# Performance work log

Hardware: AMD Instinct MI355X
Metric: run time of the kernel (lower is better)

Reference implementation:

```python
"""Hybrid bidirectional encoder layer (DEPTH layers, parallel head groups).

Per layer (sandwich RMSNorm around every sub-layer, macaron FFN pair):
  h = x + 1/2 * Post1(SwiGLU_1(Pre1(x)))
  h = h + Post2(W_out[ Norm_A(NA(.)) | Norm_B(SG(.)) | Norm_M(MemXAttn(.)) ])
  h = h + 1/2 * Post3(SwiGLU_2(Pre3(h)))
  h = FinalNorm(h)
All three token mixers read the same normalised input through ONE combined
input projection whose columns are partitioned among the head groups:
  A: 2-D neighbourhood attention on the (ROWS x GRID_W) token grid, window
     min(8, ROWS) x 16 clamped at borders, learned per-head 2-D relative bias.
  B: chunked gMLP spatial gating, u * (W_s LN(v) + b), chunks of 128 positions,
     full (bidirectional) 128x128 W_s per group.
  M: cross-attention (4 heads) into 256 memory tokens.
Inputs: x (BATCH, SEQ, D_MODEL), mem (BATCH, 256, D_MODEL), per-layer weights
stacked along a leading DEPTH axis. Output: (BATCH, SEQ, D_MODEL).
"""
import jax, jax.numpy as jnp
from jax import lax

D_MODEL = 2048
BATCH = 4
SEQ = 4096
DEPTH = 1

GRID_W = 64
N_MEM = 256
HEAD_DIM = 128
NA_HEADS = 8
NA_WIN_ROWS = 8
NA_WIN_COLS = 16
SG_GROUPS = 4
SG_CHUNK = 128
MEM_HEADS = 4
D_NA = NA_HEADS * HEAD_DIM
D_SG = SG_GROUPS * HEAD_DIM
D_MEM = MEM_HEADS * HEAD_DIM
D_MIX = D_NA + D_SG + D_MEM
D_IN = 3 * D_NA + 2 * D_SG + D_MEM
D_FF = 5632
EPS = 1e-6
NEG_INF = -1e30


def _rmsnorm(x, g):
    xf = x.astype(jnp.float32)
    y = xf * lax.rsqrt(jnp.mean(xf * xf, axis=-1, keepdims=True) + EPS)
    return (y * g.astype(jnp.float32)).astype(x.dtype)


def _layernorm(x, g, b):
    xf = x.astype(jnp.float32)
    mu = jnp.mean(xf, axis=-1, keepdims=True)
    var = jnp.mean(jnp.square(xf - mu), axis=-1, keepdims=True)
    y = (xf - mu) * lax.rsqrt(var + EPS)
    return (y * g.astype(jnp.float32) + b.astype(jnp.float32)).astype(x.dtype)


def _swiglu(x, w_gate_up, w_down):
    gu = x @ w_gate_up
    g, u = jnp.split(gu, 2, axis=-1)
    return (jax.nn.silu(g) * u) @ w_down


def _neighbourhood_attention(q, k, v, rpb):
    B, T, H, Dh = q.shape
    rows = T // GRID_W
    kh = min(NA_WIN_ROWS, rows)
    qg = q.reshape(B, rows, GRID_W, H, Dh)
    kg = k.reshape(B, rows, GRID_W, H, Dh)
    vg = v.reshape(B, rows, GRID_W, H, Dh)
    r = jnp.arange(rows)
    row_start = jnp.clip(r - kh // 2, 0, rows - kh)
    key_rows = row_start[:, None] + jnp.arange(kh)[None, :]
    k_blk = kg[:, key_rows]
    v_blk = vg[:, key_rows]
    c = jnp.arange(GRID_W)
    col_start = jnp.clip(c - NA_WIN_COLS // 2, 0, GRID_W - NA_WIN_COLS)
    col_in = (c[None, :] >= col_start[:, None]) & (c[None, :] < col_start[:, None] + NA_WIN_COLS)
    dr = key_rows - r[:, None]
    dc = jnp.clip(c[None, :] - c[:, None], -(NA_WIN_COLS - 1), NA_WIN_COLS - 1)
    bias = rpb[:, dr[:, None, :, None] + (NA_WIN_ROWS - 1),
               dc[None, :, None, :] + (NA_WIN_COLS - 1)]
    scale = Dh ** -0.5
    s = jnp.einsum('brqhd,brikhd->bhrqik', qg, k_blk).astype(jnp.float32) * scale
    s = s + bias[None].astype(jnp.float32)
    s = jnp.where(col_in[None, None, None, :, None, :], s, NEG_INF)
    p = jax.nn.softmax(s.reshape(B, H, rows, GRID_W, kh * GRID_W), axis=-1)
    p = p.reshape(B, H, rows, GRID_W, kh, GRID_W).astype(v.dtype)
    o = jnp.einsum('bhrqik,brikhd->brqhd', p, v_blk)
    return o.reshape(B, T, H * Dh)


def _spatial_gating(z, ln_g, ln_b, w_s, b_s):
    B, T, _ = z.shape
    n = T // SG_CHUNK
    u, vv = jnp.split(z, 2, axis=-1)
    vv = vv.reshape(B, n, SG_CHUNK, SG_GROUPS, HEAD_DIM)
    vv = _layernorm(vv, ln_g, ln_b)
    mixed = jnp.einsum('gpq,bnqgc->bnpgc', w_s, vv) + b_s.T[None, None, :, :, None]
    return u * mixed.reshape(B, T, D_SG)


def _memory_attention(q, mem_n, w_mem_kv):
    B, M, _ = mem_n.shape
    kv = mem_n @ w_mem_kv
    km, vm = jnp.split(kv, 2, axis=-1)
    km = km.reshape(B, M, MEM_HEADS, HEAD_DIM)
    vm = vm.reshape(B, M, MEM_HEADS, HEAD_DIM)
    s = jnp.einsum('bthd,bmhd->bhtm', q, km).astype(jnp.float32) * (HEAD_DIM ** -0.5)
    p = jax.nn.softmax(s, axis=-1).astype(vm.dtype)
    o = jnp.einsum('bhtm,bmhd->bthd', p, vm)
    return o.reshape(q.shape[0], q.shape[1], D_MEM)


def _mixer(xn, mem_n, w_in, w_mem_kv, na_rpb, sg_ln_gain, sg_ln_bias, sg_w_spatial,
           sg_b_spatial, out_norm_na, out_norm_sg, out_norm_mem, w_out):
    B, T, _ = xn.shape
    proj = xn @ w_in
    q_na, k_na, v_na, z_sg, q_mem = jnp.split(
        proj, [D_NA, 2 * D_NA, 3 * D_NA, 3 * D_NA + 2 * D_SG], axis=-1)
    shp = (B, T, NA_HEADS, HEAD_DIM)
    y_na = _neighbourhood_attention(q_na.reshape(shp), k_na.reshape(shp), v_na.reshape(shp), na_rpb)
    y_sg = _spatial_gating(jax.nn.gelu(z_sg), sg_ln_gain, sg_ln_bias, sg_w_spatial, sg_b_spatial)
    y_mem = _memory_attention(q_mem.reshape(B, T, MEM_HEADS, HEAD_DIM), mem_n, w_mem_kv)
    y = jnp.concatenate([_rmsnorm(y_na, out_norm_na),
                         _rmsnorm(y_sg, out_norm_sg),
                         _rmsnorm(y_mem, out_norm_mem)], axis=-1)
    return y @ w_out


def setup_inputs(seed: int = 0) -> dict:
    key = jax.random.key(seed)
    ks = jax.random.split(key, 32)
    L = DEPTH

    def nrm(k, shape, scale):
        return jax.random.normal(k, shape, jnp.float32) * scale

    def gain(k, shape):
        return 1.0 + 0.05 * jax.random.normal(k, shape, jnp.float32)

    return {
        "x": nrm(ks[0], (BATCH, SEQ, D_MODEL), 1.0),
        "mem": nrm(ks[1], (BATCH, N_MEM, D_MODEL), 1.0),
        "ffn1_norm_pre": gain(ks[2], (L, D_MODEL)),
        "ffn1_w_gate_up": nrm(ks[3], (L, D_MODEL, 2 * D_FF), D_MODEL ** -0.5),
        "ffn1_w_down": nrm(ks[4], (L, D_FF, D_MODEL), D_FF ** -0.5),
        "ffn1_norm_post": gain(ks[5], (L, D_MODEL)),
        "mix_norm_pre": gain(ks[6], (L, D_MODEL)),
        "mem_norm": gain(ks[7], (L, D_MODEL)),
        "w_in": nrm(ks[8], (L, D_MODEL, D_IN), D_MODEL ** -0.5),
        "w_mem_kv": nrm(ks[9], (L, D_MODEL, 2 * D_MEM), D_MODEL ** -0.5),
        "na_rpb": nrm(ks[10], (L, NA_HEADS, 2 * NA_WIN_ROWS - 1, 2 * NA_WIN_COLS - 1), 0.1),
        "sg_ln_gain": gain(ks[11], (L, SG_GROUPS, HEAD_DIM)),
        "sg_ln_bias": nrm(ks[12], (L, SG_GROUPS, HEAD_DIM), 0.02),
        "sg_w_spatial": nrm(ks[13], (L, SG_GROUPS, SG_CHUNK, SG_CHUNK), SG_CHUNK ** -0.5),
        "sg_b_spatial": nrm(ks[14], (L, SG_GROUPS, SG_CHUNK), 0.02),
        "out_norm_na": gain(ks[15], (L, D_NA)),
        "out_norm_sg": gain(ks[16], (L, D_SG)),
        "out_norm_mem": gain(ks[17], (L, D_MEM)),
        "w_out": nrm(ks[18], (L, D_MIX, D_MODEL), D_MIX ** -0.5),
        "mix_norm_post": gain(ks[19], (L, D_MODEL)),
        "ffn2_norm_pre": gain(ks[20], (L, D_MODEL)),
        "ffn2_w_gate_up": nrm(ks[21], (L, D_MODEL, 2 * D_FF), D_MODEL ** -0.5),
        "ffn2_w_down": nrm(ks[22], (L, D_FF, D_MODEL), D_FF ** -0.5),
        "ffn2_norm_post": gain(ks[23], (L, D_MODEL)),
        "final_norm": gain(ks[24], (L, D_MODEL)),
    }


def reference(x, mem, ffn1_norm_pre, ffn1_w_gate_up, ffn1_w_down, ffn1_norm_post,
              mix_norm_pre, mem_norm, w_in, w_mem_kv, na_rpb, sg_ln_gain, sg_ln_bias,
              sg_w_spatial, sg_b_spatial, out_norm_na, out_norm_sg, out_norm_mem, w_out,
              mix_norm_post, ffn2_norm_pre, ffn2_w_gate_up, ffn2_w_down, ffn2_norm_post,
              final_norm):
    h = x
    for l in range(DEPTH):
        f = _swiglu(_rmsnorm(h, ffn1_norm_pre[l]), ffn1_w_gate_up[l], ffn1_w_down[l])
        h = h + 0.5 * _rmsnorm(f, ffn1_norm_post[l])
        xn = _rmsnorm(h, mix_norm_pre[l])
        mem_n = _rmsnorm(mem, mem_norm[l])
        m = _mixer(xn, mem_n, w_in[l], w_mem_kv[l], na_rpb[l], sg_ln_gain[l], sg_ln_bias[l],
                   sg_w_spatial[l], sg_b_spatial[l], out_norm_na[l], out_norm_sg[l],
                   out_norm_mem[l], w_out[l])
        h = h + _rmsnorm(m, mix_norm_post[l])
        f = _swiglu(_rmsnorm(h, ffn2_norm_pre[l]), ffn2_w_gate_up[l], ffn2_w_down[l])
        h = h + 0.5 * _rmsnorm(f, ffn2_norm_post[l])
        h = _rmsnorm(h, final_norm[l])
    return h
```

## Files before the change

### kernel.hip

```cpp
#include <hip/hip_runtime.h>
#include <hip/hip_cooperative_groups.h>
#include <cstdio>
namespace cg = cooperative_groups;

#ifndef MULTI_LAUNCH
#define MULTI_LAUNCH 0
#endif
#ifndef NAIVE_GEMM
#define NAIVE_GEMM 0
#endif
#ifndef NAIVE_P5
#define NAIVE_P5 0
#endif

#ifndef PROBE_PH
#define PROBE_PH (-1)
#define PROBE_N 0
#endif

#ifndef P5_REP_PRE
#define P5_REP_PRE 1
#define P5_REP_NA 1
#define P5_REP_MEM 1
#define P5_REP_SG 1
// ... 259 lines not shown
#pragma unroll
            for (int j = 0; j < 2; ++j) { g[i][j] = (f32x4){0.f, 0.f, 0.f, 0.f}; u[i][j] = (f32x4){0.f, 0.f, 0.f, 0.f}; }
        const bf16_t* ap = A + (size_t)(row0 + fr) * K + fq * 8; const bf16_t* bp = Wt + (size_t)(wrow + fr) * K + fq * 8;
        for (int k = 0; k < K; k += 32) {
            bf16x8 a[4], bg[2], bu[2];
#pragma unroll
            for (int i = 0; i < 4; ++i) a[i] = *(const bf16x8*)(ap + (size_t)i * 16 * K + k);
#pragma unroll
            for (int j = 0; j < 2; ++j) { bg[j] = *(const bf16x8*)(bp + (size_t)j * 16 * K + k); bu[j] = *(const bf16x8*)(bp + (size_t)(128 + j * 16) * K + k); }
#pragma unroll
            for (int i = 0; i < 4; ++i)
#pragma unroll
                for (int j = 0; j < 2; ++j) { g[i][j] = mfma16(bg[j], a[i], g[i][j]); u[i][j] = mfma16(bu[j], a[i], u[i][j]); }
        }
#pragma unroll
        for (int i = 0; i < 4; ++i)
#pragma unroll
            for (int j = 0; j < 2; ++j) {
                u32x2 w; w.x = pk2(silu_mul(g[i][j].x, u[i][j].x), silu_mul(g[i][j].y, u[i][j].y)); w.y = pk2(silu_mul(g[i][j].z, u[i][j].z), silu_mul(g[i][j].w, u[i][j].w));
                *(u32x2*)(H + (size_t)(row0 + i * 16 + fr) * DFF + h0 + j * 16 + fq * 4) = w;
            }
    }
}

__device__ __forceinline__ void transpose_item(const float* W, int K, int N, bf16_t* WT, int kb, int nbd, int src0, LAS float* scr, int lane) {
    const int k0 = kb * 64;
#pragma unroll 4
    for (int i = 0; i < 16; ++i) {
        const int kk = 4 * i + (lane >> 4);
        const f32x4 v = *(const f32x4*)(W + (size_t)(k0 + kk) * N + src0 + (lane & 15) * 4);
        LAS float* s = scr + kk * 65 + (lane & 15) * 4; s[0] = v.x; s[1] = v.y; s[2] = v.z; s[3] = v.w;
    }
    const int c = lane & 7;
#pragma unroll
    for (int jj = 0; jj < 8; ++jj) {
        const int n = (lane >> 3) + 8 * jj; const LAS float* s = scr + (8 * c) * 65 + n;
        u32x4 o; o.x = pk2(s[0], s[65]); o.y = pk2(s[2 * 65], s[3 * 65]); o.z = pk2(s[4 * 65], s[5 * 65]); o.w = pk2(s[6 * 65], s[7 * 65]);
        *(u32x4*)(WT + (size_t)(nbd * 64 + n) * K + k0 + 8 * c) = o;
    }
}
__device__ __forceinline__ int map_gu(int nb) { const int j = nb >> 2, part = nb & 3; return part < 2 ? 128 * j + 64 * part : DFF + 128 * j + 64 * (part - 2); }
__device__ __forceinline__ int map_win(int nb) { const int n = nb * 64; return n < 2048 ? n : n < 2560 ? n + 1024 : n < 3072 ? n + 1536 : n < 4096 ? n - 1024 : n - 512; }

__device__ __forceinline__ void norm_row_bf16(const float* xr, const float* g, bf16_t* o, int lane) {
    f32x4 v[8]; float s = 0.f;
#pragma unroll
    for (int j = 0; j < 8; ++j) { v[j] = *(const f32x4*)(xr + 256 * j + 4 * lane); s += (v[j].x * v[j].x + v[j].y * v[j].y) + (v[j].z * v[j].z + v[j].w * v[j].w); }
    const float rs = rsqrtf(wave_sum(s) * (1.0f / DM) + EPS);
#pragma unroll
    for (int j = 0; j < 8; ++j) { const f32x4 gv = *(const f32x4*)(g + 256 * j + 4 * lane);
        u32x2 w; w.x = pk2(v[j].x * rs * gv.x, v[j].y * rs * gv.y); w.y = pk2(v[j].z * rs * gv.z, v[j].w * rs * gv.w);
        *(u32x2*)(o + 256 * j + 4 * lane) = w; }
}
template <bool FINAL>
__device__ __forceinline__ void resid_row(const bf16_t* f, const float* hin, float* hout, const float* gpost, float alpha, const float* gnext, bf16_t* xn, float* fin, int lane) {
    f32x4 v[8]; float s = 0.f;
#pragma unroll
    for (int j = 0; j < 8; ++j) { const u32x2 w = *(const u32x2*)(f + 256 * j + 4 * lane); v[j] = (f32x4){bflo(w.x), bfhi(w.x), bflo(w.y), bfhi(w.y)};
        s += (v[j].x * v[j].x + v[j].y * v[j].y) + (v[j].z * v[j].z + v[j].w * v[j].w); }
    const float rs = rsqrtf(wave_sum(s) * (1.0f / DM) + EPS) * alpha;
    float s2 = 0.f;
#pragma unroll
    for (int j = 0; j < 8; ++j) { const f32x4 gv = *(const f32x4*)(gpost + 256 * j + 4 * lane); const f32x4 hv = *(const f32x4*)(hin + 256 * j + 4 * lane);
        v[j] = hv + v[j] * rs * gv; s2 += (v[j].x * v[j].x + v[j].y * v[j].y) + (v[j].z * v[j].z + v[j].w * v[j].w);
        if (!FINAL) *(f32x4*)(hout + 256 * j + 4 * lane) = v[j]; }
    const float rs2 = rsqrtf(wave_sum(s2) * (1.0f / DM) + EPS);
#pragma unroll
    for (int j = 0; j < 8; ++j) { const f32x4 gv = *(const f32x4*)(gnext + 256 * j + 4 * lane); const f32x4 o = v[j] * rs2 * gv;
        if (FINAL) *(f32x4*)(fin + 256 * j + 4 * lane) = o;
        else { u32x2 w; w.x = pk2(o.x, o.y); w.y = pk2(o.z, o.w); *(u32x2*)(xn + 256 * j + 4 * lane) = w; } }
}
__device__ __forceinline__ void rescale_row(bf16_t* y, const float* gna, const float* gsg, const float* gmem, int lane) {
    u32x4 w[4]; float ss[4];
#pragma unroll
    for (int j = 0; j < 4; ++j) { w[j] = *(const u32x4*)(y + 512 * j + 8 * lane);
        const float a0 = bflo(w[j].x), a1 = bfhi(w[j].x), a2 = bflo(w[j].y), a3 = bfhi(w[j].y), a4 = bflo(w[j].z), a5 = bfhi(w[j].z), a6 = bflo(w[j].w), a7 = bfhi(w[j].w);
        ss[j] = (a0 * a0 + a1 * a1) + (a2 * a2 + a3 * a3) + (a4 * a4 + a5 * a5) + (a6 * a6 + a7 * a7); }
    const float rna = rsqrtf(wave_sum(ss[0] + ss[1]) * (1.0f / 1024) + EPS), rsg = rsqrtf(wave_sum(ss[2]) * (1.0f / 512) + EPS), rme = rsqrtf(wave_sum(ss[3]) * (1.0f / 512) + EPS);
#pragma unroll
    for (int j = 0; j < 4; ++j) {
        const float* g = (j < 2 ? gna + 512 * j : j == 2 ? gsg : gmem) + 8 * lane; const float r = j < 2 ? rna : j == 2 ? rsg : rme;
        const f32x4 g0 = *(const f32x4*)g, g1 = *(const f32x4*)(g + 4);
        u32x4 o; o.x = pk2(bflo(w[j].x) * r * g0.x, bfhi(w[j].x) * r * g0.y); o.y = pk2(bflo(w[j].y) * r * g0.z, bfhi(w[j].y) * r * g0.w);
        o.z = pk2(bflo(w[j].z) * r * g1.x, bfhi(w[j].z) * r * g1.y); o.w = pk2(bflo(w[j].w) * r * g1.z, bfhi(w[j].w) * r * g1.w);
        *(u32x4*)(y + 512 * j + 8 * lane) = o; }
}

struct Ptrs {
    const float* in[25]; float* out; unsigned char* ws;
};
constexpr int VVT_LD = 136, KSTR = 272, KT_BYTES = 69632, VSTR_NA = 144, VSTR_MEM = 272, RPB_OFF = 143360;
static_assert(KT_BYTES + 512 * VSTR_NA <= RPB_OFF && KT_BYTES + 256 * VSTR_MEM <= RPB_OFF && 512 * VVT_LD * 2 <= RPB_OFF && RPB_OFF + 8 * 465 * 4 <= LDS_BYTES, "P5 LDS map");

template <bool NA>
__device__ __forceinline__ void attn_row(f32x4 (&o)[8], float& m, float& l, const bf16x8 (&qf)[4], const LAS unsigned char* kp, const LAS unsigned char* vp, const int vstr,
                                         const LAS float* br, const int qc, const int kc0  ) {
    bf16x8 kf[2][4];
#pragma unroll
    for (int a = 0; a < 2; ++a)
#pragma unroll
        for (int dc = 0; dc < 4; ++dc) kf[a][dc] = *(const LAS bf16x8*)(kp + a * 16 * KSTR + dc * 64);
    u32x2 vlo[8], vhi[8];
#pragma unroll
    for (int d = 0; d < 8; ++d) { vlo[d] = *(const LAS u32x2*)(vp + d * 16 * vstr); vhi[d] = *(const LAS u32x2*)(vp + d * 16 * vstr + 32); }
    f32x4 s0 = (f32x4){0.f, 0.f, 0.f, 0.f}, s1 = (f32x4){0.f, 0.f, 0.f, 0.f};
#pragma unroll
    for (int dc = 0; dc < 4; ++dc) { s0 = mfma16(kf[0][dc], qf[dc], s0); s1 = mfma16(kf[1][dc], qf[dc], s1); }
    if (NA) {
        const int cs = min(max(qc - 8, 0), 48);
#pragma unroll
        for (int e = 0; e < 4; ++e) {
            const int k0 = kc0 + e, k1 = kc0 + 16 + e;
            s0[e] = (k0 >= cs && k0 < cs + 16) ? s0[e] + br[min(max(k0 - qc, -15), 15) + 15] : -1.0e30f;
            s1[e] = (k1 >= cs && k1 < cs + 16) ? s1[e] + br[min(max(k1 - qc, -15), 15) + 15] : -1.0e30f;
        }
    }
    float mx = fmaxf(fmaxf(fmaxf(s0.x, s0.y), fmaxf(s0.z, s0.w)), fmaxf(fmaxf(s1.x, s1.y), fmaxf(s1.z, s1.w)));
    mx = fmaxf(mx, __shfl_xor(mx, 16)); mx = fmaxf(mx, __shfl_xor(mx, 32));
    const float mn = fmaxf(m, mx), alpha = fexp2(m - mn); m = mn;
#pragma unroll
    for (int e = 0; e < 4; ++e) { s0[e] = fexp2(s0[e] - mn); s1[e] = fexp2(s1[e] - mn); }
    l = l * alpha + ((s0.x + s0.y) + (s0.z + s0.w)) + ((s1.x + s1.y) + (s1.z + s1.w));
    u32x4 pw; pw.x = pk2(s0.x, s0.y); pw.y = pk2(s0.z, s0.w); pw.z = pk2(s1.x, s1.y); pw.w = pk2(s1.z, s1.w);
    const bf16x8 pb = __builtin_bit_cast(bf16x8, pw);
#pragma unroll
    for (int d = 0; d < 8; ++d) {
        u32x4 vw; vw.x = vlo[d].x; vw.y = vlo[d].y; vw.z = vhi[d].x; vw.w = vhi[d].y;
        o[d] = mfma16(__builtin_bit_cast(bf16x8, vw), pb, o[d] * alpha);
    }
}
__device__ __forceinline__ void attn_init(f32x4 (&o)[8], float& m, float& l) {
#pragma unroll
    for (int d = 0; d < 8; ++d) o[d] = (f32x4){0.f, 0.f, 0.f, 0.f};
    m = -3.0e38f; l = 0.f;
}
__device__ __forceinline__ void attn_finish(const f32x4 (&o)[8], float l, bf16_t* yp) {
    l += __shfl_xor(l, 16); l += __shfl_xor(l, 32);
    const float inv = frcp(l);
#pragma unroll
    for (int d = 0; d < 8; ++d) { u32x2 w; w.x = pk2(o[d].x * inv, o[d].y * inv); w.y = pk2(o[d].z * inv, o[d].w * inv); *(u32x2*)(yp + d * 16) = w; }
}
#define P5_LAUNDER() int tid = tid_in; asm volatile("" : "+v"(tid)); const int lane = tid & 63, fr = lane & 15, fq = lane >> 4
__device__ __forceinline__ void p5_unit(const Ptrs& P, LAS unsigned char* lds, int unit, int tid_in, int wave) {
    const bf16_t* proj = (const bf16_t*)(P.ws + WS_PROJ); const bf16_t* vt = (const bf16_t*)(P.ws + WS_VT);
    const bf16_t* km = (const bf16_t*)(P.ws + WS_KM); const bf16_t* vmt = (const bf16_t*)(P.ws + WS_VMT);
    const bf16_t* wsb = (const bf16_t*)(P.ws + WS_WSB);
    bf16_t* Y = (bf16_t*)(P.ws + WS_XN);
    const int b = unit >> 6, r = unit & 63, tok0 = b * SEQ + r * 64;
    const int rs = min(max(r - 4, 0), 56);
    LAS float* rpb = (LAS float*)(lds + RPB_OFF);
    LAS bf16_t* vvt = (LAS bf16_t*)lds;
    __syncthreads();
    for (int i = tid_in; i < 8 * 15 * 31; i += 512) rpb[i] = P.in[10][i] * LOG2E;
    for (int rep = 0; rep < P5_REP_PRE; ++rep) {
        P5_LAUNDER(); (void)fr; (void)fq;
        const int g = wave & 3, q = (wave >> 2) * 64 + lane, ctok = b * SEQ + (r >> 1) * 128;
        const bf16_t* vs = vt + (size_t)(1024 + g * 128) * VT_LD + ctok + q;
        float s = 0.f, ss = 0.f;
#pragma unroll 16
        for (int c = 0; c < 128; ++c) { const float x = bf1(vs[(size_t)c * VT_LD]); s += x; ss += x * x; }
        const float mu = s * (1.0f / 128), var = fmaxf(ss * (1.0f / 128) - mu * mu, 0.f), rstd = rsqrtf(var + EPS);
        const float* lg = P.in[11] + g * 128; const float* lb = P.in[12] + g * 128;
#pragma unroll 16
        for (int c = 0; c < 128; ++c) { const float x = bf1(vs[(size_t)c * VT_LD]); const float yv = (x - mu) * rstd * lg[c] + lb[c];
            vvt[(g * 128 + c) * VVT_LD + q] = (bf16_t)(pk2(yv, 0.f) & 0xffffu); }
    }
    __syncthreads();
    for (int rep = 0; rep < P5_REP_SG; ++rep) {
        P5_LAUNDER();
        const int g = wave & 3, half = wave >> 2;
#pragma unroll 1
        for (int pb = 0; pb < 2; ++pb) {
            const int pl = half * 32 + pb * 16 + fr, pp = (r & 1) * 64 + pl;
            f32x4 acc[8];
#pragma unroll
            for (int c = 0; c < 8; ++c) acc[c] = (f32x4){0.f, 0.f, 0.f, 0.f};
#pragma unroll
            for (int qc = 0; qc < 4; ++qc) {
                const bf16x8 wf = *(const bf16x8*)(wsb + (size_t)(g * 128 + pp) * 128 + qc * 32 + fq * 8);
#pragma unroll
                for (int c = 0; c < 8; ++c) {
                    const bf16x8 af = *(const LAS bf16x8*)(vvt + (g * 128 + c * 16 + fr) * VVT_LD + qc * 32 + fq * 8);
                    acc[c] = mfma16(af, wf, acc[c]);
                }
            }
            const float bs = P.in[14][g * 128 + pp];
            const bf16_t* up = proj + ((size_t)tok0 + pl) * PROJ_LD + 2048 + g * 128 + fq * 4;
            bf16_t* yp = Y + ((size_t)tok0 + pl) * DM + 1024 + g * 128 + fq * 4;
#pragma unroll
            for (int c = 0; c < 8; ++c) { const u32x2 uw = *(const u32x2*)(up + c * 16);
                u32x2 w; w.x = pk2(bflo(uw.x) * (acc[c].x + bs), bfhi(uw.x) * (acc[c].y + bs)); w.y = pk2(bflo(uw.y) * (acc[c].z + bs), bfhi(uw.y) * (acc[c].w + bs));
                *(u32x2*)(yp + c * 16) = w; }
        }
    }
    for (int rep = 0; rep < P5_REP_NA; ++rep) {
        P5_LAUNDER();
        const int hh = wave & 3, qp = wave >> 2, qbA = 2 * qp, qbB = 2 * qp + 1;
        const int w0A = qp == 0 ? 0 : 24, w0B = qp == 0 ? 8 : 32;
        const unsigned kgo = (unsigned)((tid >> 6) * PROJ_LD + (tid & 63) * 8) * 2u, vgo = (unsigned)((tid >> 3) * VT_LD + (tid & 7) * 8) * 2u;
        const unsigned klo = (unsigned)((((tid >> 4) & 3) * 64 + (tid >> 6)) * KSTR + (tid & 15) * 16), vlo = (unsigned)((tid >> 3) * VSTR_NA + (tid & 7) * 16);
#pragma unroll 1
        for (int hg = 0; hg < 2; ++hg) {
            const int h = hg * 4 + hh;
            bf16x8 qfA[4], qfB[4];
            { const bf16_t* qa = proj + ((size_t)tok0 + qbA * 16 + fr) * PROJ_LD + h * 128 + fq * 8; const bf16_t* qb_ = qa + (size_t)16 * PROJ_LD;
#pragma unroll
              for (int dc = 0; dc < 4; ++dc) { qfA[dc] = *(const bf16x8*)(qa + dc * 32); qfB[dc] = *(const bf16x8*)(qb_ + dc * 32); } }
            f32x4 oA[8], oB[8]; float mA, lA, mB, lB; attn_init(oA, mA, lA); attn_init(oB, mB, lB);
#pragma unroll 1
            for (int i = 0; i < 8; ++i) {
                const size_t ktok = (size_t)b * SEQ + (rs + i) * 64;
                const char* kg = (const char*)(proj + ktok * PROJ_LD + 1024 + hg * 512); const char* vg = (const char*)(vt + (size_t)(hg * 512) * VT_LD + ktok);
                u32x4 tk[8];
#pragma unroll
                for (int j = 0; j < 8; ++j) tk[j] = *(const u32x4*)(kg + (size_t)j * (8 * PROJ_LD * 2) + kgo);
                __syncthreads();
#pragma unroll
                for (int j = 0; j < 8; ++j) *(LAS u32x4*)(lds + klo + j * (8 * KSTR)) = tk[j];
                __builtin_amdgcn_sched_barrier(0);
#pragma unroll
                for (int j = 0; j < 8; ++j) tk[j] = *(const u32x4*)(vg + (size_t)j * (64 * VT_LD * 2) + vgo);
#pragma unroll
                for (int j = 0; j < 8; ++j) *(LAS u32x4*)(lds + KT_BYTES + vlo + j * (64 * VSTR_NA)) = tk[j];
                __syncthreads();
                const LAS float* br = rpb + h * 465 + (rs - r + 7 + i) * 31;
                attn_row<true>(oA, mA, lA, qfA, lds + (hh * 64 + w0A + fr) * KSTR + fq * 16, lds + KT_BYTES + (hh * 128 + fr) * VSTR_NA + (w0A + fq * 4) * 2, VSTR_NA, br, qbA * 16 + fr, w0A + fq * 4);
                __builtin_amdgcn_sched_barrier(0);
                attn_row<true>(oB, mB, lB, qfB, lds + (hh * 64 + w0B + fr) * KSTR + fq * 16, lds + KT_BYTES + (hh * 128 + fr) * VSTR_NA + (w0B + fq * 4) * 2, VSTR_NA, br, qbB * 16 + fr, w0B + fq * 4);
                __builtin_amdgcn_sched_barrier(0);
            }
            attn_finish(oA, lA, Y + ((size_t)tok0 + qbA * 16 + fr) * DM + h * 128 + fq * 4);
            attn_finish(oB, lB, Y + ((size_t)tok0 + qbB * 16 + fr) * DM + h * 128 + fq * 4);
        }
    }
    for (int rep = 0; rep < P5_REP_MEM; ++rep) {
        P5_LAUNDER();
        const int hh = wave & 1, qb = wave >> 1;
        const unsigned kgo = (unsigned)((tid >> 5) * 512 + (tid & 31) * 8) * 2u, vgo = (unsigned)((tid >> 4) * 1024 + (tid & 15) * 8) * 2u;
        const unsigned klo = (unsigned)((((tid >> 4) & 1) * 128 + (tid >> 5)) * KSTR + (tid & 15) * 16), vlo = (unsigned)((tid >> 4) * VSTR_MEM + (tid & 15) * 16);
#pragma unroll 1
        for (int hp = 0; hp < 2; ++hp) {
            const int hm = hp * 2 + hh;
            bf16x8 qf[4];
            { const bf16_t* qa = proj + ((size_t)tok0 + qb * 16 + fr) * PROJ_LD + 2560 + hm * 128 + fq * 8;
#pragma unroll
              for (int dc = 0; dc < 4; ++dc) qf[dc] = *(const bf16x8*)(qa + dc * 32); }
            f32x4 o[8]; float m, l; attn_init(o, m, l);
#pragma unroll 1
            for (int kh = 0; kh < 2; ++kh) {
                const char* kg = (const char*)(km + (size_t)(b * 256 + kh * 128) * 512 + hp * 256); const char* vg = (const char*)(vmt + (size_t)(hp * 256) * 1024 + b * 256 + kh * 128);
                u32x4 tk[8];
#pragma unroll
                for (int j = 0; j < 8; ++j) tk[j] = *(const u32x4*)(kg + (size_t)j * (16 * 512 * 2) + kgo);
                __syncthreads();
#pragma unroll
                for (int j = 0; j < 8; ++j) *(LAS u32x4*)(lds + klo + j * (16 * KSTR)) = tk[j];
                __builtin_amdgcn_sched_barrier(0);
#pragma unroll
                for (int j = 0; j < 8; ++j) tk[j] = *(const u32x4*)(vg + (size_t)j * (32 * 1024 * 2) + vgo);
#pragma unroll
                for (int j = 0; j < 8; ++j) *(LAS u32x4*)(lds + KT_BYTES + vlo + j * (32 * VSTR_MEM)) = tk[j];
                __syncthreads();
#pragma unroll 1
                for (int rr = 0; rr < 4; ++rr)
                    attn_row<false>(o, m, l, qf, lds + (hh * 128 + rr * 32 + fr) * KSTR + fq * 16, lds + KT_BYTES + (hh * 128 + fr) * VSTR_MEM + (rr * 32 + fq * 4) * 2, VSTR_MEM, rpb, 0, 0);
            }
            attn_finish(o, l, Y + ((size_t)tok0 + qb * 16 + fr) * DM + 1536 + hm * 128 + fq * 4);
        }
    }
    __builtin_amdgcn_fence(__ATOMIC_RELEASE, "workgroup"); __syncthreads(); __builtin_amdgcn_fence(__ATOMIC_ACQUIRE, "workgroup");
    P5_LAUNDER(); (void)fr; (void)fq;
    for (int t = wave; t < 64; t += 8) rescale_row(Y + ((size_t)tok0 + t) * DM, P.in[15], P.in[16], P.in[17], lane);
}

__device__ __forceinline__ void naive_p5(const Ptrs& P, int gw, int ngw, int lane) {
    const bf16_t* proj = (const bf16_t*)(P.ws + WS_PROJ); const bf16_t* vt = (const bf16_t*)(P.ws + WS_VT);
    const bf16_t* km = (const bf16_t*)(P.ws + WS_KM); const bf16_t* vmt = (const bf16_t*)(P.ws + WS_VMT);
    bf16_t* Y = (bf16_t*)(P.ws + WS_XN);
    for (int task = gw; task < MTOK * 16; task += ngw) {
        const int t = task >> 4, sub = task & 15, b = t / SEQ, pos = t % SEQ;
        if (sub < 12) {
            const bool na = sub < 8; const int h = na ? sub : sub - 8;
            const unsigned qw = *(const unsigned*)(proj + (size_t)t * PROJ_LD + (na ? 0 : 2560) + h * 128 + 2 * lane);
            const float q0 = bflo(qw), q1 = bfhi(qw);
            const int r = pos >> 6, c = pos & 63, rs = min(max(r - 4, 0), 56), cs = min(max(c - 8, 0), 48);
// ... 49 lines not shown
__device__ __forceinline__ XcdBarrier xcd_barrier_post(unsigned* bar, volatile LAS unsigned* st) {
    XcdBarrier b; b.bar = bar; b.x = xb_xcc_id(); b.st = st;
    if (threadIdx.x == 0) (void)xb_add(&bar[XB_XCNT(b.x)], 1u);
    return b;
}
__device__ __forceinline__ void xcd_barrier_complete(unsigned* bar, unsigned x, unsigned& nloc, unsigned& nx) {
    const unsigned G = gridDim.x * gridDim.y * gridDim.z;
    unsigned sum, cnt, mine, sp = 0u;
    for (;;) {
        sum = 0u; cnt = 0u; mine = 0u;
#pragma unroll
        for (unsigned j = 0; j < 16; ++j) { const unsigned c = xb_ld(&bar[XB_XCNT(j)]); sum += c; cnt += (c > 0u) ? 1u : 0u; mine = (j == x) ? c : mine; }
        if (sum == G) break;
        __builtin_amdgcn_s_sleep(1);
        if ((++sp & 255u) == 0u) { if (xb_ld(&bar[XB_TMO])) break; if (sp > XB_SPIN_CAP) { atomicAdd(&bar[XB_TMO], 1u); break; } }
    }
    nloc = mine > 0u ? mine : 1u; nx = cnt > 0u ? cnt : 1u;
}
__device__ __forceinline__ void xcd_barrier(const XcdBarrier& b) {
    asm volatile("s_waitcnt vmcnt(0)" ::: "memory");
    __syncthreads();
    if (threadIdx.x == 0) {
        unsigned* bar = b.bar;
        __builtin_amdgcn_s_waitcnt(0);
        unsigned nloc = b.st[0], nx = b.st[1];
        if (nloc == 0u) { xcd_barrier_complete(bar, b.x, nloc, nx); b.st[0] = nloc; b.st[1] = nx; }
        const unsigned old = xb_add(&bar[XB_XSUB(b.x)], 1u);
        const unsigned gen = old / nloc;
        if (old + 1u == (gen + 1u) * nloc) {
            __builtin_amdgcn_fence(__ATOMIC_RELEASE, "agent");
            asm volatile("s_waitcnt vmcnt(0)" ::: "memory");
            const unsigned og = xb_add(&bar[XB_TOP], 1u);
            const unsigned tg = og / nx;
            if (og + 1u == (tg + 1u) * nx) xb_add(&bar[XB_TOPGEN], 1u);
            else XB_SPIN(xb_ld(&bar[XB_TOPGEN]) == tg, bar);
            __builtin_amdgcn_fence(__ATOMIC_ACQUIRE, "agent");
            xb_add(&bar[XB_XGEN(b.x)], 1u);
            asm volatile("s_waitcnt vmcnt(0)" ::: "memory");
        } else {
            XB_SPIN(xb_ld(&bar[XB_XGEN(b.x)]) == gen, bar);
            __builtin_amdgcn_fence(__ATOMIC_ACQUIRE, "agent");
            asm volatile("s_waitcnt vmcnt(0)" ::: "memory");
        }
    }
    __syncthreads();
}

struct Args { const float* in[25]; float* out; unsigned char* ws; int ph_lo, ph_hi; };

__global__ void __launch_bounds__(512, 2) fwd_kernel(Args a) {
    extern __shared__ __attribute__((aligned(16))) unsigned char smem[];
    LAS unsigned char* lds = (LAS unsigned char*)smem;
    cg::grid_group grid = cg::this_grid();
    const int tid0 = threadIdx.x;
    const int G = gridDim.x, bid = blockIdx.x, ngw = G * 8;
    Ptrs P;
#pragma unroll
    for (int i = 0; i < 25; ++i) P.in[i] = a.in[i];
    P.out = a.out; P.ws = a.ws;
    unsigned char* ws = a.ws;
    bf16_t* XN = (bf16_t*)(ws + WS_XN); bf16_t* H = (bf16_t*)(ws + WS_H); bf16_t* F = (bf16_t*)(ws + WS_F);

    int probe_rep = 0;
    const bool multi = (a.ph_hi - a.ph_lo) > 1;
    volatile LAS unsigned* xb_st = (volatile LAS unsigned*)(lds + LDS_BYTES - 16);
    XcdBarrier bar; bar.bar = (unsigned*)(ws + WS_BAR); bar.x = 0; bar.st = xb_st;
    if (multi) { if (tid0 == 0) { xb_st[0] = 0u; xb_st[1] = 0u; } __syncthreads(); bar = xcd_barrier_post((unsigned*)(ws + WS_BAR), xb_st); }
    if (a.ph_hi > 1000) grid.sync();
    if (PROBE_PH == 99) for (int i = 0; i < PROBE_N; ++i) xcd_barrier(bar);
    for (int ph = a.ph_lo; ph < a.ph_hi; ++ph) {
        if (ph == 6 && !NAIVE_P5) continue;
        int tid = tid0; asm volatile("" : "+v"(tid));
        const int lane = tid & 63, wave = __builtin_amdgcn_readfirstlane(tid >> 6), gw = bid * 8 + wave;
        const bool is_gemm = (ph == 1 || ph == 2 || ph == 4 || ph == 7 || ph == 9 || ph == 10);
        if (is_gemm) {
            pg8::GP p; p.K = DM; p.G = G; p.c = bid; p.mode = 1; p.ld = DM; p.out = F; p.nM0 = 64; p.nN0 = 8; p.total = 512;
            p.proj = (bf16_t*)(ws + WS_PROJ); p.vt = (bf16_t*)(ws + WS_VT); p.km = (bf16_t*)(ws + WS_KM); p.vmt = (bf16_t*)(ws + WS_VMT);
            const bf16_t* win = (const bf16_t*)(ws + WS_WIN); const bf16_t* wmkv = (const bf16_t*)(ws + WS_WMKV); const bf16_t* memn = (const bf16_t*)(ws + WS_MEMN);
            p.A0 = XN; p.B0 = (const bf16_t*)(ws + WS_WOUT);
            p.A1 = win + (size_t)3072 * DM; p.B1 = XN; p.A2 = memn; p.B2 = wmkv; p.A3 = wmkv + (size_t)512 * DM; p.B3 = memn;
            if (ph == 1 || ph == 9) { p.B0 = (const bf16_t*)(ws + (ph == 1 ? WS_WGU1 : WS_WGU2)); p.nN0 = 44; p.total = 64 * 44; p.mode = 0; p.out = H; }
            else if (ph == 2 || ph == 10) { p.A0 = H; p.B0 = (const bf16_t*)(ws + (ph == 2 ? WS_WD1 : WS_WD2)); p.K = DFF; }
            else if (ph == 4) { p.B0 = win; p.nN0 = 12; p.total = 1168; p.mode = 2; }
#if NAIVE_GEMM
            if (p.mode == 0) simple_gemm_swiglu(p.A0, p.B0, H, gw, ngw, lane);
            else {
                simple_gemm_job(p.A0, p.B0, p.nM0 * 256, p.nN0 * 256, p.K, 0, p.proj, p.vt, p.km, p.vmt, p.mode, p.out, p.ld, gw, ngw, lane);
                if (p.mode == 2) {
                    simple_gemm_job(p.A1, p.B1, 6 * 256, 64 * 256, p.K, 1, p.proj, p.vt, p.km, p.vmt, 2, p.out, p.ld, gw, ngw, lane);
                    simple_gemm_job(p.A2, p.B2, 4 * 256, 2 * 256, p.K, 2, p.proj, p.vt, p.km, p.vmt, 2, p.out, p.ld, gw, ngw, lane);
                    simple_gemm_job(p.A3, p.B3, 2 * 256, 4 * 256, p.K, 3, p.proj, p.vt, p.km, p.vmt, 2, p.out, p.ld, gw, ngw, lane);
                }
            }
#else
            pg8::gemm_phase(lds, p, tid);
#endif
        } else if (ph == 0) {
            LAS float* scr = (LAS float*)(lds + wave * (64 * 65 * 4));
            constexpr int I_GU = 32 * 176, I_D = 88 * 32, I_IN = 32 * 72, I_MKV = 32 * 16, I_OUT = 32 * 32;
            constexpr int NITEMS = 2 * I_GU + 2 * I_D + I_IN + I_MKV + I_OUT;
            for (int it = gw; it < NITEMS; it += ngw) {
                int r = it;
                if (r < I_GU) { const int nb = r % 176; transpose_item(P.in[3], DM, NGU, (bf16_t*)(ws + WS_WGU1), r / 176, nb, map_gu(nb), scr, lane); continue; } r -= I_GU;
                if (r < I_GU) { const int nb = r % 176; transpose_item(P.in[21], DM, NGU, (bf16_t*)(ws + WS_WGU2), r / 176, nb, map_gu(nb), scr, lane); continue; } r -= I_GU;
                if (r < I_D) { const int nb = r % 32; transpose_item(P.in[4], DFF, DM, (bf16_t*)(ws + WS_WD1), r / 32, nb, nb * 64, scr, lane); continue; } r -= I_D;
                if (r < I_D) { const int nb = r % 32; transpose_item(P.in[22], DFF, DM, (bf16_t*)(ws + WS_WD2), r / 32, nb, nb * 64, scr, lane); continue; } r -= I_D;
                if (r < I_IN) { const int nb = r % 72; transpose_item(P.in[8], DM, 4608, (bf16_t*)(ws + WS_WIN), r / 72, nb, map_win(nb), scr, lane); continue; } r -= I_IN;
                if (r < I_MKV) { const int nb = r % 16; transpose_item(P.in[9], DM, 1024, (bf16_t*)(ws + WS_WMKV), r / 16, nb, nb * 64, scr, lane); continue; } r -= I_MKV;
                { const int nb = r % 32; transpose_item(P.in[18], DM, DM, (bf16_t*)(ws + WS_WOUT), r / 32, nb, nb * 64, scr, lane); }
            }
            for (int i = gw * 64 + lane; i < 4 * 128 * 128 / 2; i += ngw * 64) { const float2 v = *(const float2*)(P.in[13] + 2 * i); ((unsigned*)(ws + WS_WSB))[i] = pk2(v.x, v.y); }
            for (int m = gw; m < MTOK; m += ngw) norm_row_bf16(P.in[0] + (size_t)m * DM, P.in[2], XN + (size_t)m * DM, lane);
            for (int m = gw; m < 1024; m += ngw) norm_row_bf16(P.in[1] + (size_t)m * DM, P.in[7], (bf16_t*)(ws + WS_MEMN) + (size_t)m * DM, lane);
        } else if (ph == 3) {
            for (int m = gw; m < MTOK; m += ngw) resid_row<false>(F + (size_t)m * DM, P.in[0] + (size_t)m * DM, P.out + (size_t)m * DM, P.in[5], 0.5f, P.in[6], XN + (size_t)m * DM, nullptr, lane);
        } else if (ph == 8) {
            for (int m = gw; m < MTOK; m += ngw) resid_row<false>(F + (size_t)m * DM, P.out + (size_t)m * DM, P.out + (size_t)m * DM, P.in[19], 1.0f, P.in[20], XN + (size_t)m * DM, nullptr, lane);
        } else if (ph == 11) {
            for (int m = gw; m < MTOK; m += ngw) resid_row<true>(F + (size_t)m * DM, P.out + (size_t)m * DM, nullptr, P.in[23], 0.5f, P.in[24], nullptr, P.out + (size_t)m * DM, lane);
        } else if (ph == 5) {
#if NAIVE_P5
            naive_p5(P, gw, ngw, lane);
#else
            for (int u = bid; u < 256; u += G) p5_unit(P, lds, u, tid, wave);
#endif
        } else if (ph == 6) {
            for (int m = gw; m < MTOK; m += ngw) rescale_row(XN + (size_t)m * DM, P.in[15], P.in[16], P.in[17], lane);
        }
        if (ph + 1 < a.ph_hi) xcd_barrier(bar);
        if (ph == PROBE_PH && probe_rep < PROBE_N) { ++probe_rep; --ph; }
    }
}

extern "C" void kernel_launch(void* const* d_in, const int* in_sizes, int n_in, void* d_out, int out_size, void* d_ws, size_t ws_size, hipStream_t stream) {
    static int grid = 0;
    if (grid == 0) {
        if (n_in != 25 || out_size != MTOK * DM || ws_size < WS_TOTAL) { fprintf(stderr, "kernel_launch: unexpected problem (n_in %d, out %d, ws %zu < %zu)\n", n_in, out_size, ws_size, (size_t)WS_TOTAL); grid = -1; return; }
        int dev = 0, cus = 0, per_cu = 0;
        (void)hipGetDevice(&dev);
        (void)hipDeviceGetAttribute(&cus, hipDeviceAttributeMultiprocessorCount, dev);
        (void)hipFuncSetAttribute((const void*)fwd_kernel, hipFuncAttributeMaxDynamicSharedMemorySize, LDS_BYTES);
        (void)hipOccupancyMaxActiveBlocksPerMultiprocessor(&per_cu, (const void*)fwd_kernel, 512, LDS_BYTES);
        if (per_cu < 1) { fprintf(stderr, "kernel_launch: occupancy query says %d blocks per CU\n", per_cu); per_cu = 1; }
        grid = cus * 1;
        (void)hipGetLastError();
    }
    if (grid < 0) return;
    Args a{};
    for (int i = 0; i < 25; ++i) a.in[i] = (const float*)d_in[i];
    a.out = (float*)d_out; a.ws = (unsigned char*)d_ws;
#if MULTI_LAUNCH
    for (int ph = 0; ph < NPHASE; ++ph) {
        if (ph == 6 && !NAIVE_P5) continue;
        a.ph_lo = ph; a.ph_hi = ph + 1;
        hipLaunchKernelGGL(fwd_kernel, dim3(grid), dim3(512), LDS_BYTES, stream, a);
    }
#else
    a.ph_lo = 0; a.ph_hi = NPHASE;
    (void)hipMemsetAsync((unsigned char*)d_ws + WS_BAR, 0, 16384, stream);
    void* args[] = {&a};
    hipError_t e = hipLaunchCooperativeKernel((const void*)fwd_kernel, dim3(grid), dim3(512), args, LDS_BYTES, stream);
    if (e != hipSuccess) fprintf(stderr, "cooperative launch failed: %s (grid %d)\n", hipGetErrorString(e), grid);
#endif
}
```

Before: 2.778 ms.

## Store residual stream in bf16, prefetch NA K tiles, cache SG LN input in LDS

The intermediate residual h is now stored as bf16 in the first half of the output buffer instead of fp32, which halves residual read/write traffic in the norm phases. This costs some precision in the residual stream. Neighbourhood attention flattens its head-group and row loops into one 16-step loop that prefetches the next K tile while the current step is computed. In attn_row, the QK MFMAs are issued before the V fragment LDS loads. The spatial-gating LayerNorm stages its input column into LDS during the stats pass, so the normalize pass reads LDS instead of strided global memory, and thread/wave id computation is tweaked.

```diff
diff --git a/kernel.hip b/kernel.hip
--- a/kernel.hip
+++ b/kernel.hip
@@ -335,23 +335,28 @@
         u32x2 w; w.x = pk2(v[j].x * rs * gv.x, v[j].y * rs * gv.y); w.y = pk2(v[j].z * rs * gv.z, v[j].w * rs * gv.w);
         *(u32x2*)(o + 256 * j + 4 * lane) = w; }
 }
-template <bool FINAL>
-__device__ __forceinline__ void resid_row(const bf16_t* f, const float* hin, float* hout, const float* gpost, float alpha, const float* gnext, bf16_t* xn, float* fin, int lane) {
+template <bool FINAL, bool HIN_F32>
+__device__ __forceinline__ void resid_row(const bf16_t* f, const void* hin, bf16_t* hout, const float* gpost, float alpha, const float* gnext, bf16_t* xn, float* fin, int lane) {
     f32x4 v[8]; float s = 0.f;
 #pragma unroll
     for (int j = 0; j < 8; ++j) { const u32x2 w = *(const u32x2*)(f + 256 * j + 4 * lane); v[j] = (f32x4){bflo(w.x), bfhi(w.x), bflo(w.y), bfhi(w.y)};
         s += (v[j].x * v[j].x + v[j].y * v[j].y) + (v[j].z * v[j].z + v[j].w * v[j].w); }
+    f32x4 hv[8];
+#pragma unroll
+    for (int j = 0; j < 8; ++j) {
+        if (HIN_F32) hv[j] = *(const f32x4*)((const float*)hin + 256 * j + 4 * lane);
+        else { const u32x2 w = *(const u32x2*)((const bf16_t*)hin + 256 * j + 4 * lane); hv[j] = (f32x4){bflo(w.x), bfhi(w.x), bflo(w.y), bfhi(w.y)}; } }
     const float rs = rsqrtf(wave_sum(s) * (1.0f / DM) + EPS) * alpha;
     float s2 = 0.f;
 #pragma unroll
-    for (int j = 0; j < 8; ++j) { const f32x4 gv = *(const f32x4*)(gpost + 256 * j + 4 * lane); const f32x4 hv = *(const f32x4*)(hin + 256 * j + 4 * lane);
-        v[j] = hv + v[j] * rs * gv; s2 += (v[j].x * v[j].x + v[j].y * v[j].y) + (v[j].z * v[j].z + v[j].w * v[j].w);
-        if (!FINAL) *(f32x4*)(hout + 256 * j + 4 * lane) = v[j]; }
+    for (int j = 0; j < 8; ++j) { const f32x4 gv = *(const f32x4*)(gpost + 256 * j + 4 * lane);
+        v[j] = hv[j] + v[j] * rs * gv; s2 += (v[j].x * v[j].x + v[j].y * v[j].y) + (v[j].z * v[j].z + v[j].w * v[j].w); }
     const float rs2 = rsqrtf(wave_sum(s2) * (1.0f / DM) + EPS);
 #pragma unroll
     for (int j = 0; j < 8; ++j) { const f32x4 gv = *(const f32x4*)(gnext + 256 * j + 4 * lane); const f32x4 o = v[j] * rs2 * gv;
         if (FINAL) *(f32x4*)(fin + 256 * j + 4 * lane) = o;
-        else { u32x2 w; w.x = pk2(o.x, o.y); w.y = pk2(o.z, o.w); *(u32x2*)(xn + 256 * j + 4 * lane) = w; } }
+        else { u32x2 w; w.x = pk2(o.x, o.y); w.y = pk2(o.z, o.w); *(u32x2*)(xn + 256 * j + 4 * lane) = w;
+               u32x2 hw; hw.x = pk2(v[j].x, v[j].y); hw.y = pk2(v[j].z, v[j].w); *(u32x2*)(hout + 256 * j + 4 * lane) = hw; } }
 }
 __device__ __forceinline__ void rescale_row(bf16_t* y, const float* gna, const float* gsg, const float* gmem, int lane) {
     u32x4 w[4]; float ss[4];
@@ -383,12 +388,13 @@
     for (int a = 0; a < 2; ++a)
 #pragma unroll
         for (int dc = 0; dc < 4; ++dc) kf[a][dc] = *(const LAS bf16x8*)(kp + a * 16 * KSTR + dc * 64);
+    f32x4 s0 = (f32x4){0.f, 0.f, 0.f, 0.f}, s1 = (f32x4){0.f, 0.f, 0.f, 0.f};
+#pragma unroll
+    for (int dc = 0; dc < 4; ++dc) { s0 = mfma16(kf[0][dc], qf[dc], s0); s1 = mfma16(kf[1][dc], qf[dc], s1); }
+    __builtin_amdgcn_sched_barrier(0);
     u32x2 vlo[8], vhi[8];
 #pragma unroll
     for (int d = 0; d < 8; ++d) { vlo[d] = *(const LAS u32x2*)(vp + d * 16 * vstr); vhi[d] = *(const LAS u32x2*)(vp + d * 16 * vstr + 32); }
-    f32x4 s0 = (f32x4){0.f, 0.f, 0.f, 0.f}, s1 = (f32x4){0.f, 0.f, 0.f, 0.f};
-#pragma unroll
-    for (int dc = 0; dc < 4; ++dc) { s0 = mfma16(kf[0][dc], qf[dc], s0); s1 = mfma16(kf[1][dc], qf[dc], s1); }
     if (NA) {
         const int cs = min(max(qc - 8, 0), 48);
 #pragma unroll
@@ -440,13 +446,14 @@
         const int g = wave & 3, q = (wave >> 2) * 64 + lane, ctok = b * SEQ + (r >> 1) * 128;
         const bf16_t* vs = vt + (size_t)(1024 + g * 128) * VT_LD + ctok + q;
         float s = 0.f, ss = 0.f;
-#pragma unroll 16
-        for (int c = 0; c < 128; ++c) { const float x = bf1(vs[(size_t)c * VT_LD]); s += x; ss += x * x; }
+        LAS bf16_t* vq = vvt + (g * 128) * VVT_LD + q;
+#pragma unroll 32
+        for (int c = 0; c < 128; ++c) { const bf16_t xb = vs[(size_t)c * VT_LD]; const float x = bf1(xb); s += x; ss += x * x; vq[c * VVT_LD] = xb; }
         const float mu = s * (1.0f / 128), var = fmaxf(ss * (1.0f / 128) - mu * mu, 0.f), rstd = rsqrtf(var + EPS);
         const float* lg = P.in[11] + g * 128; const float* lb = P.in[12] + g * 128;
 #pragma unroll 16
-        for (int c = 0; c < 128; ++c) { const float x = bf1(vs[(size_t)c * VT_LD]); const float yv = (x - mu) * rstd * lg[c] + lb[c];
-            vvt[(g * 128 + c) * VVT_LD + q] = (bf16_t)(pk2(yv, 0.f) & 0xffffu); }
+        for (int c = 0; c < 128; ++c) { const float x = bf1(vq[c * VVT_LD]); const float yv = (x - mu) * rstd * lg[c] + lb[c];
+            vq[c * VVT_LD] = (bf16_t)(pk2(yv, 0.f) & 0xffffu); }
     }
     __syncthreads();
     for (int rep = 0; rep < P5_REP_SG; ++rep) {
@@ -482,38 +489,46 @@
         const int w0A = qp == 0 ? 0 : 24, w0B = qp == 0 ? 8 : 32;
         const unsigned kgo = (unsigned)((tid >> 6) * PROJ_LD + (tid & 63) * 8) * 2u, vgo = (unsigned)((tid >> 3) * VT_LD + (tid & 7) * 8) * 2u;
         const unsigned klo = (unsigned)((((tid >> 4) & 3) * 64 + (tid >> 6)) * KSTR + (tid & 15) * 16), vlo = (unsigned)((tid >> 3) * VSTR_NA + (tid & 7) * 16);
+        bf16x8 qfA[4], qfB[4];
+        f32x4 oA[8], oB[8]; float mA, lA, mB, lB;
+        u32x4 tk[8];
+        {   const size_t ktok = (size_t)b * SEQ + rs * 64;
+            const char* kg = (const char*)(proj + ktok * PROJ_LD + 1024);
+#pragma unroll
+            for (int j = 0; j < 8; ++j) tk[j] = *(const u32x4*)(kg + (size_t)j * (8 * PROJ_LD * 2) + kgo); }
 #pragma unroll 1
-        for (int hg = 0; hg < 2; ++hg) {
-            const int h = hg * 4 + hh;
-            bf16x8 qfA[4], qfB[4];
-            { const bf16_t* qa = proj + ((size_t)tok0 + qbA * 16 + fr) * PROJ_LD + h * 128 + fq * 8; const bf16_t* qb_ = qa + (size_t)16 * PROJ_LD;
-#pragma unroll
-              for (int dc = 0; dc < 4; ++dc) { qfA[dc] = *(const bf16x8*)(qa + dc * 32); qfB[dc] = *(const bf16x8*)(qb_ + dc * 32); } }
-            f32x4 oA[8], oB[8]; float mA, lA, mB, lB; attn_init(oA, mA, lA); attn_init(oB, mB, lB);
-#pragma unroll 1
-            for (int i = 0; i < 8; ++i) {
-                const size_t ktok = (size_t)b * SEQ + (rs + i) * 64;
-                const char* kg = (const char*)(proj + ktok * PROJ_LD + 1024 + hg * 512); const char* vg = (const char*)(vt + (size_t)(hg * 512) * VT_LD + ktok);
-                u32x4 tk[8];
-#pragma unroll
-                for (int j = 0; j < 8; ++j) tk[j] = *(const u32x4*)(kg + (size_t)j * (8 * PROJ_LD * 2) + kgo);
+        for (int st = 0; st < 16; ++st) {
+            const int hg = st >> 3, i = st & 7, h = hg * 4 + hh;
+            if (i == 0) {
+                const bf16_t* qa = proj + ((size_t)tok0 + qbA * 16 + fr) * PROJ_LD + h * 128 + fq * 8; const bf16_t* qb_ = qa + (size_t)16 * PROJ_LD;
+#pragma unroll
+                for (int dc = 0; dc < 4; ++dc) { qfA[dc] = *(const bf16x8*)(qa + dc * 32); qfB[dc] = *(const bf16x8*)(qb_ + dc * 32); }
+                attn_init(oA, mA, lA); attn_init(oB, mB, lB);
+            }
+            {   u32x4 tv[8];
+                const char* vg = (const char*)(vt + (size_t)(hg * 512) * VT_LD + (size_t)b * SEQ + (rs + i) * 64);
+#pragma unroll
+                for (int j = 0; j < 8; ++j) tv[j] = *(const u32x4*)(vg + (size_t)j * (64 * VT_LD * 2) + vgo);
                 __syncthreads();
 #pragma unroll
                 for (int j = 0; j < 8; ++j) *(LAS u32x4*)(lds + klo + j * (8 * KSTR)) = tk[j];
-                __builtin_amdgcn_sched_barrier(0);
-#pragma unroll
-                for (int j = 0; j < 8; ++j) tk[j] = *(const u32x4*)(vg + (size_t)j * (64 * VT_LD * 2) + vgo);
-#pragma unroll
-                for (int j = 0; j < 8; ++j) *(LAS u32x4*)(lds + KT_BYTES + vlo + j * (64 * VSTR_NA)) = tk[j];
-                __syncthreads();
-                const LAS float* br = rpb + h * 465 + (rs - r + 7 + i) * 31;
-                attn_row<true>(oA, mA, lA, qfA, lds + (hh * 64 + w0A + fr) * KSTR + fq * 16, lds + KT_BYTES + (hh * 128 + fr) * VSTR_NA + (w0A + fq * 4) * 2, VSTR_NA, br, qbA * 16 + fr, w0A + fq * 4);
-                __builtin_amdgcn_sched_barrier(0);
-                attn_row<true>(oB, mB, lB, qfB, lds + (hh * 64 + w0B + fr) * KSTR + fq * 16, lds + KT_BYTES + (hh * 128 + fr) * VSTR_NA + (w0B + fq * 4) * 2, VSTR_NA, br, qbB * 16 + fr, w0B + fq * 4);
-                __builtin_amdgcn_sched_barrier(0);
-            }
-            attn_finish(oA, lA, Y + ((size_t)tok0 + qbA * 16 + fr) * DM + h * 128 + fq * 4);
-            attn_finish(oB, lB, Y + ((size_t)tok0 + qbB * 16 + fr) * DM + h * 128 + fq * 4);
+#pragma unroll
+                for (int j = 0; j < 8; ++j) *(LAS u32x4*)(lds + KT_BYTES + vlo + j * (64 * VSTR_NA)) = tv[j]; }
+            __syncthreads();
+            {   const int sn = st < 15 ? st + 1 : 15, hgn = sn >> 3, in_ = sn & 7;
+                const char* kg = (const char*)(proj + ((size_t)b * SEQ + (rs + in_) * 64) * PROJ_LD + 1024 + hgn * 512);
+#pragma unroll
+                for (int j = 0; j < 8; ++j) tk[j] = *(const u32x4*)(kg + (size_t)j * (8 * PROJ_LD * 2) + kgo); }
+            __builtin_amdgcn_sched_barrier(0);
+            const LAS float* br = rpb + h * 465 + (rs - r + 7 + i) * 31;
+            attn_row<true>(oA, mA, lA, qfA, lds + (hh * 64 + w0A + fr) * KSTR + fq * 16, lds + KT_BYTES + (hh * 128 + fr) * VSTR_NA + (w0A + fq * 4) * 2, VSTR_NA, br, qbA * 16 + fr, w0A + fq * 4);
+            __builtin_amdgcn_sched_barrier(0);
+            attn_row<true>(oB, mB, lB, qfB, lds + (hh * 64 + w0B + fr) * KSTR + fq * 16, lds + KT_BYTES + (hh * 128 + fr) * VSTR_NA + (w0B + fq * 4) * 2, VSTR_NA, br, qbB * 16 + fr, w0B + fq * 4);
+            __builtin_amdgcn_sched_barrier(0);
+            if (i == 7) {
+                attn_finish(oA, lA, Y + ((size_t)tok0 + qbA * 16 + fr) * DM + h * 128 + fq * 4);
+                attn_finish(oB, lB, Y + ((size_t)tok0 + qbB * 16 + fr) * DM + h * 128 + fq * 4);
+            }
         }
     }
     for (int rep = 0; rep < P5_REP_MEM; ++rep) {
@@ -669,7 +684,7 @@
     extern __shared__ __attribute__((aligned(16))) unsigned char smem[];
     LAS unsigned char* lds = (LAS unsigned char*)smem;
     cg::grid_group grid = cg::this_grid();
-    const int tid0 = threadIdx.x;
+    const int wave0 = __builtin_amdgcn_readfirstlane((int)threadIdx.x >> 6);
     const int G = gridDim.x, bid = blockIdx.x, ngw = G * 8;
     Ptrs P;
 #pragma unroll
@@ -682,12 +697,12 @@
     const bool multi = (a.ph_hi - a.ph_lo) > 1;
     volatile LAS unsigned* xb_st = (volatile LAS unsigned*)(lds + LDS_BYTES - 16);
     XcdBarrier bar; bar.bar = (unsigned*)(ws + WS_BAR); bar.x = 0; bar.st = xb_st;
-    if (multi) { if (tid0 == 0) { xb_st[0] = 0u; xb_st[1] = 0u; } __syncthreads(); bar = xcd_barrier_post((unsigned*)(ws + WS_BAR), xb_st); }
+    if (multi) { if (threadIdx.x == 0) { xb_st[0] = 0u; xb_st[1] = 0u; } __syncthreads(); bar = xcd_barrier_post((unsigned*)(ws + WS_BAR), xb_st); }
     if (a.ph_hi > 1000) grid.sync();
     if (PROBE_PH == 99) for (int i = 0; i < PROBE_N; ++i) xcd_barrier(bar);
     for (int ph = a.ph_lo; ph < a.ph_hi; ++ph) {
         if (ph == 6 && !NAIVE_P5) continue;
-        int tid = tid0; asm volatile("" : "+v"(tid));
+        int tid = wave0 * 64 + (int)__builtin_amdgcn_mbcnt_hi(~0u, __builtin_amdgcn_mbcnt_lo(~0u, 0u)); asm volatile("" : "+v"(tid));
         const int lane = tid & 63, wave = __builtin_amdgcn_readfirstlane(tid >> 6), gw = bid * 8 + wave;
         const bool is_gemm = (ph == 1 || ph == 2 || ph == 4 || ph == 7 || ph == 9 || ph == 10);
         if (is_gemm) {
@@ -730,11 +745,11 @@
             for (int m = gw; m < MTOK; m += ngw) norm_row_bf16(P.in[0] + (size_t)m * DM, P.in[2], XN + (size_t)m * DM, lane);
             for (int m = gw; m < 1024; m += ngw) norm_row_bf16(P.in[1] + (size_t)m * DM, P.in[7], (bf16_t*)(ws + WS_MEMN) + (size_t)m * DM, lane);
         } else if (ph == 3) {
-            for (int m = gw; m < MTOK; m += ngw) resid_row<false>(F + (size_t)m * DM, P.in[0] + (size_t)m * DM, P.out + (size_t)m * DM, P.in[5], 0.5f, P.in[6], XN + (size_t)m * DM, nullptr, lane);
+            for (int m = gw; m < MTOK; m += ngw) resid_row<false, true>(F + (size_t)m * DM, P.in[0] + (size_t)m * DM, (bf16_t*)(P.out + (size_t)m * DM), P.in[5], 0.5f, P.in[6], XN + (size_t)m * DM, nullptr, lane);
         } else if (ph == 8) {
-            for (int m = gw; m < MTOK; m += ngw) resid_row<false>(F + (size_t)m * DM, P.out + (size_t)m * DM, P.out + (size_t)m * DM, P.in[19], 1.0f, P.in[20], XN + (size_t)m * DM, nullptr, lane);
+            for (int m = gw; m < MTOK; m += ngw) resid_row<false, false>(F + (size_t)m * DM, P.out + (size_t)m * DM, (bf16_t*)(P.out + (size_t)m * DM), P.in[19], 1.0f, P.in[20], XN + (size_t)m * DM, nullptr, lane);
         } else if (ph == 11) {
-            for (int m = gw; m < MTOK; m += ngw) resid_row<true>(F + (size_t)m * DM, P.out + (size_t)m * DM, nullptr, P.in[23], 0.5f, P.in[24], nullptr, P.out + (size_t)m * DM, lane);
+            for (int m = gw; m < MTOK; m += ngw) resid_row<true, false>(F + (size_t)m * DM, P.out + (size_t)m * DM, nullptr, P.in[23], 0.5f, P.in[24], nullptr, P.out + (size_t)m * DM, lane);
         } else if (ph == 5) {
 #if NAIVE_P5
             naive_p5(P, gw, ngw, lane);
```

Measured after the change: 2.720 ms. 1.02x faster.
